# Optimization experiments

Hardware: AMD Instinct MI355X
Metric: run time of the kernel (lower is better)

## Reference

```python
import jax, jax.numpy as jnp
from jax import lax

D_MODEL = 1024
BATCH = 32
SEQ = 2048
DEPTH = 4
DEC_BATCH = 32
DEC_SEQ = 32
PAST_LEN = 1024

CHUNK = 64
HEAD_DIM = 64
ROPE_THETA = 500000.0
NORM_EPS = 1e-6
NEG_INF = -1e30
Q_BLOCK = 128
A_HEADS = 8
A_Q_LORA = 256
A_KV_LORA = 128
A_NOPE = 64
A_ROPE = 32
A_QK = A_NOPE + A_ROPE
A_V = 64
A_SCALE = A_QK ** -0.5
B_HEADS = 8
B_BACK_CHUNKS = 8
B_REACH = B_BACK_CHUNKS * CHUNK
B_MAX_REL = 128
C_HEADS = 16
C_KV_HEADS = 2
C_WINDOW = 128
C_ROT = HEAD_DIM // 4
HEAD_SCALE = HEAD_DIM ** -0.5
D_FF = 2816
N_EVEN = (DEPTH + 1) // 2
N_ODD = DEPTH // 2
EVEN_IN = A_Q_LORA + A_KV_LORA + A_ROPE + 3 * B_HEADS * HEAD_DIM
MIX_EVEN = A_HEADS * A_V + B_HEADS * HEAD_DIM
ODD_IN = (C_HEADS + 2 * C_KV_HEADS) * HEAD_DIM
MIX_ODD = C_HEADS * HEAD_DIM


def rms_norm(x, g):
    xf = x.astype(jnp.float32)
    y = xf * lax.rsqrt(jnp.mean(xf * xf, axis=-1, keepdims=True) + NORM_EPS)
    return (y * g.astype(jnp.float32)).astype(x.dtype)


def rope(x, pos, n_rot):
    half = n_rot // 2
    inv = ROPE_THETA ** (-jnp.arange(half, dtype=jnp.float32) / half)
    ang = pos.astype(jnp.float32)[:, None] * inv[None, :]
    cos = jnp.cos(ang)[:, None, :]
    sin = jnp.sin(ang)[:, None, :]
    xf = x.astype(jnp.float32)
    x1, x2 = xf[..., :half], xf[..., half:n_rot]
    out = jnp.concatenate([x1 * cos - x2 * sin, x2 * cos + x1 * sin, xf[..., n_rot:]], axis=-1)
    return out.astype(x.dtype)


def swiglu(x, w_gate, w_up, w_down):
    a = jnp.einsum('btd,df->btf', x, w_gate)
    b = jnp.einsum('btd,df->btf', x, w_up)
    return jnp.einsum('btf,fd->btd', jax.nn.silu(a) * b, w_down)


def attn_probs(s, mask, sink=None):
    s = jnp.where(mask, s, NEG_INF)
    if sink is not None:
        sk = jnp.broadcast_to(sink.astype(jnp.float32)[None, :, None, None], s.shape[:-1] + (1,))
        return jax.nn.softmax(jnp.concatenate([s, sk], axis=-1), axis=-1)[..., :-1]
    return jax.nn.softmax(s, axis=-1)


def mla_attend(qn, qp, k_nope, kpe, v, mask):
    b, q = qn.shape[:2]
    s = jnp.einsum('bqhd,bkhd->bhqk', qn, k_nope) + jnp.einsum('bqhd,bkd->bhqk', qp, kpe)
    p = attn_probs(s.astype(jnp.float32) * A_SCALE, mask)
    return jnp.einsum('bhqk,bkhd->bqhd', p.astype(v.dtype), v).reshape(b, q, A_HEADS * A_V)


def mla_prompt(qn, qp, k_nope, kpe, v):
    b, s_len = qn.shape[:2]
    key_chunk = jnp.arange(s_len) // CHUNK

    def one_block(i):
        start = i * Q_BLOCK
        qnb = lax.dynamic_slice_in_dim(qn, start, Q_BLOCK, axis=1)
        qpb = lax.dynamic_slice_in_dim(qp, start, Q_BLOCK, axis=1)
        q_chunk = (start + jnp.arange(Q_BLOCK)) // CHUNK
        mask = key_chunk[None, :] <= q_chunk[:, None]
        return mla_attend(qnb, qpb, k_nope, kpe, v, mask)

    out = lax.map(one_block, jnp.arange(s_len // Q_BLOCK))
    return jnp.moveaxis(out, 0, 1).reshape(b, s_len, -1)


def band_attend(q, k, v, q_pos, k_pos, rel_table):
    b, nq, h, d = q.shape
    rel = jnp.clip(q_pos[:, None] - k_pos[None, :], -B_MAX_REL, B_MAX_REL) + B_MAX_REL
    bias = rel_table.astype(jnp.float32)[:, rel]
    s = jnp.einsum('bqhd,bkhd->bhqk', q, k).astype(jnp.float32) * HEAD_SCALE + bias[None]
    p = attn_probs(s, (k_pos >= 0)[None, :])
    return jnp.einsum('bhqk,bkhd->bqhd', p.astype(v.dtype), v).reshape(b, nq, h * d)


def swa_attend(q, k, v, k_pos, sinks):
    b, nq, h, d = q.shape
    kvh = k.shape[2]
    g = h // kvh
    nk = k.shape[1]
    qg = q.reshape(b, nq, kvh, g, d)
    s = jnp.einsum('bqkgd,bskd->bkgqs', qg, k).astype(jnp.float32).reshape(b, h, nq, nk) * HEAD_SCALE
    p = attn_probs(s, (k_pos >= 0)[None, :], sinks).reshape(b, kvh, g, nq, nk)
    return jnp.einsum('bkgqs,bskd->bqkgd', p.astype(v.dtype), v).reshape(b, nq, h * d)


def sweep_chunks(attend, q, k, v, reach):
    b, s_len = q.shape[:2]
    pad = ((0, 0), (reach, 0), (0, 0), (0, 0))
    kp, vp = jnp.pad(k, pad), jnp.pad(v, pad)
    band = reach + CHUNK

    def one_chunk(c):
        start = c * CHUNK
        qc = lax.dynamic_slice_in_dim(q, start, CHUNK, axis=1)
        kc = lax.dynamic_slice_in_dim(kp, start, band, axis=1)
        vc = lax.dynamic_slice_in_dim(vp, start, band, axis=1)
        q_pos = start + jnp.arange(CHUNK)
        k_pos = start - reach + jnp.arange(band)
        return attend(qc, kc, vc, q_pos, k_pos)

    out = lax.map(one_chunk, jnp.arange(s_len // CHUNK))
    return jnp.moveaxis(out, 0, 1).reshape(b, s_len, -1)


def even_mixer(h, pos, i, w, cache):
    b, t, _ = h.shape
    proj = jnp.einsum('btd,dc->btc', h, w['even_w_in'][i])
    c0 = A_Q_LORA
    c1 = c0 + A_KV_LORA
    c2 = c1 + A_ROPE
    cq = rms_norm(proj[..., :c0], w['mla_q_norm'][i])
    ckv = rms_norm(proj[..., c0:c1], w['mla_kv_norm'][i])
    kpe = rope(proj[:, :, None, c1:c2], pos, A_ROPE)[:, :, 0, :]
    qkv_b = proj[..., c2:].reshape(b, t, 3, B_HEADS, HEAD_DIM)
    q_b, k_b, v_b = qkv_b[:, :, 0], qkv_b[:, :, 1], qkv_b[:, :, 2]
    q_a = jnp.einsum('btr,rc->btc', cq, w['mla_w_uq'][i]).reshape(b, t, A_HEADS, A_QK)
    qn = q_a[..., :A_NOPE]
    qp = rope(q_a[..., A_NOPE:], pos, A_ROPE)
    w_ukv = w['mla_w_ukv'][i]
    rel_table = w['band_rel_bias'][i]
    band_fn = lambda qc, kc, vc, qpos, kpos: band_attend(qc, kc, vc, qpos, kpos, rel_table)
    if cache is None:
        kv = jnp.einsum('btr,rc->btc', ckv, w_ukv).reshape(b, t, A_HEADS, A_NOPE + A_V)
        out_a = mla_prompt(qn, qp, kv[..., :A_NOPE], kpe, kv[..., A_NOPE:])
        out_b = sweep_chunks(band_fn, q_b, k_b, v_b, B_REACH)
        keep = min(B_REACH, t)
        new = (ckv, kpe, k_b[:, t - keep:], v_b[:, t - keep:])
    else:
        c_ckv, c_kpe, c_k, c_v = cache
        ckv_all = jnp.concatenate([c_ckv, ckv], axis=1)
        kpe_all = jnp.concatenate([c_kpe, kpe], axis=1)
        n_all = ckv_all.shape[1]
        kv = jnp.einsum('btr,rc->btc', ckv_all, w_ukv).reshape(b, n_all, A_HEADS, A_NOPE + A_V)
        out_a = mla_attend(qn, qp, kv[..., :A_NOPE], kpe_all, kv[..., A_NOPE:], jnp.ones((t, n_all), bool))
        nb = c_k.shape[1]
        k_pos = pos[0] - nb + jnp.arange(nb + t)
        out_b = band_fn(q_b, jnp.concatenate([c_k, k_b], axis=1), jnp.concatenate([c_v, v_b], axis=1), pos, k_pos)
        new = (ckv, kpe, k_b, v_b)
    out = jnp.concatenate([out_a, out_b], axis=-1)
    return jnp.einsum('btc,cd->btd', out, w['even_w_out'][i]), new


def odd_mixer(h, pos, i, w, cache):
    b, t, _ = h.shape
    proj = jnp.einsum('btd,dc->btc', h, w['odd_w_in'][i])
    nq = C_HEADS * HEAD_DIM
    nk = C_KV_HEADS * HEAD_DIM
    q = rope(proj[..., :nq].reshape(b, t, C_HEADS, HEAD_DIM), pos, C_ROT)
    k = rope(proj[..., nq:nq + nk].reshape(b, t, C_KV_HEADS, HEAD_DIM), pos, C_ROT)
    v = proj[..., nq + nk:].reshape(b, t, C_KV_HEADS, HEAD_DIM)
    sinks = w['swa_sinks'][i]
    swa_fn = lambda qc, kc, vc, qpos, kpos: swa_attend(qc, kc, vc, kpos, sinks)
    if cache is None:
        out = sweep_chunks(swa_fn, q, k, v, C_WINDOW)
        keep = min(C_WINDOW, t)
        new = (k[:, t - keep:], v[:, t - keep:])
    else:
        c_k, c_v = cache
        nc = c_k.shape[1]
        k_pos = pos[0] - nc + jnp.arange(nc + t)
        out = swa_fn(q, jnp.concatenate([c_k, k], axis=1), jnp.concatenate([c_v, v], axis=1), pos, k_pos)
        new = (k, v)
    return jnp.einsum('btc,cd->btd', out, w['odd_w_out'][i]), new


def trunk(x, pos, caches, w):
    new = ([], [], [], [], [], [])
    for l in range(DEPTH):
        g = w['norm_g'][l]
        ff_a = swiglu(rms_norm(x, g[0]), w['ffn_w_gate'][l, 0], w['ffn_w_up'][l, 0], w['ffn_w_down'][l, 0])
        x = x + 0.5 * rms_norm(ff_a, g[1])
        h = rms_norm(x, g[2])
        i = l // 2
        if l % 2 == 0:
            lc = None if caches is None else (caches[0][i], caches[1][i], caches[2][i], caches[3][i])
            mix, st = even_mixer(h, pos, i, w, lc)
            for j in range(4):
                new[j].append(st[j])
        else:
            lc = None if caches is None else (caches[4][i], caches[5][i])
            mix, st = odd_mixer(h, pos, i, w, lc)
            new[4].append(st[0])
            new[5].append(st[1])
        x = x + rms_norm(mix, g[3])
        ff_b = swiglu(rms_norm(x, g[4]), w['ffn_w_gate'][l, 1], w['ffn_w_up'][l, 1], w['ffn_w_down'][l, 1])
        x = x + 0.5 * rms_norm(ff_b, g[5])
    return x, [jnp.stack(s, axis=0) for s in new]


def setup_inputs(seed: int = 0) -> dict:
    key = jax.random.key(seed)
    ks = jax.random.split(key, 22)
    nrm = lambda k, shape, s: jax.random.normal(k, shape, jnp.float32) * s
    b_cache = min(B_REACH, PAST_LEN)
    c_cache = min(C_WINDOW, PAST_LEN)
    return {
        'x_prompt': nrm(ks[0], (BATCH, SEQ, D_MODEL), 1.0),
        'x_sample': nrm(ks[1], (DEC_BATCH, DEC_SEQ, D_MODEL), 1.0),
        'cache_mla_ckv': nrm(ks[2], (N_EVEN, DEC_BATCH, PAST_LEN, A_KV_LORA), 1.0),
        'cache_mla_kpe': nrm(ks[3], (N_EVEN, DEC_BATCH, PAST_LEN, A_ROPE), 1.0),
        'cache_band_k': nrm(ks[4], (N_EVEN, DEC_BATCH, b_cache, B_HEADS, HEAD_DIM), 1.0),
        'cache_band_v': nrm(ks[5], (N_EVEN, DEC_BATCH, b_cache, B_HEADS, HEAD_DIM), 1.0),
        'cache_swa_k': nrm(ks[6], (N_ODD, DEC_BATCH, c_cache, C_KV_HEADS, HEAD_DIM), 1.0),
        'cache_swa_v': nrm(ks[7], (N_ODD, DEC_BATCH, c_cache, C_KV_HEADS, HEAD_DIM), 1.0),
        'norm_g': 1.0 + nrm(ks[8], (DEPTH, 6, D_MODEL), 0.02),
        'ffn_w_gate': nrm(ks[9], (DEPTH, 2, D_MODEL, D_FF), D_MODEL ** -0.5),
        'ffn_w_up': nrm(ks[10], (DEPTH, 2, D_MODEL, D_FF), D_MODEL ** -0.5),
        'ffn_w_down': nrm(ks[11], (DEPTH, 2, D_FF, D_MODEL), D_FF ** -0.5),
        'even_w_in': nrm(ks[12], (N_EVEN, D_MODEL, EVEN_IN), D_MODEL ** -0.5),
        'mla_q_norm': 1.0 + nrm(ks[13], (N_EVEN, A_Q_LORA), 0.02),
        'mla_w_uq': nrm(ks[14], (N_EVEN, A_Q_LORA, A_HEADS * A_QK), A_Q_LORA ** -0.5),
        'mla_kv_norm': 1.0 + nrm(ks[15], (N_EVEN, A_KV_LORA), 0.02),
        'mla_w_ukv': nrm(ks[16], (N_EVEN, A_KV_LORA, A_HEADS * (A_NOPE + A_V)), A_KV_LORA ** -0.5),
        'band_rel_bias': nrm(ks[17], (N_EVEN, B_HEADS, 2 * B_MAX_REL + 1), 0.5),
# ... rest of the reference not shown
```

## Files before the change

kernel.hip:

```cpp
#include <hip/hip_runtime.h>
#include <hip/hip_cooperative_groups.h>
#include <cstdio>
#include <cmath>
namespace cg = cooperative_groups;

#define DI __device__ __forceinline__
#define LAS __attribute__((address_space(3)))
typedef unsigned short bf16_t;
typedef short bf16x8 __attribute__((ext_vector_type(8)));
typedef float f32x4 __attribute__((ext_vector_type(4)));
typedef float f32x2 __attribute__((ext_vector_type(2)));
typedef float f32x16 __attribute__((ext_vector_type(16)));
typedef unsigned u32x4 __attribute__((ext_vector_type(4)));
typedef unsigned u32x2 __attribute__((ext_vector_type(2)));
typedef __bf16 bf2_t __attribute__((ext_vector_type(2)));

constexpr int TP = 65536, TS = 1024, T = TP + TS;
constexpr int DM = 1024, DFF = 2816;
constexpr float EPS = 1e-6f;
constexpr float LOG2E = 1.4426950408889634f;
constexpr int NPH = 1 + 4 * 12 + 1;

constexpr size_t WS_CTL = 0;
constexpr size_t WS_ROPEA = 4096;
constexpr size_t WS_ROPEC = WS_ROPEA + 2048 * 16 * 8;
constexpr size_t WS_W = WS_ROPEC + 2048 * 8 * 8;
constexpr size_t W_FFN = 8650752, W_GU = 0, W_D = 5767168;
constexpr size_t W_EVB = 8 * W_FFN, W_EV = 4128768;
constexpr size_t WE_IN = 0, WE_INV = 2097152, WE_UQ = 2621440, WE_UK = 2818048, WE_UV = 2949120, WE_OUT = 3080192;
constexpr size_t W_ODB = W_EVB + 2 * W_EV, W_OD = 2621440;
constexpr size_t WO_IN = 0, WO_INV = 1310720, WO_OUT = 1572864;
constexpr size_t W_TOTAL = W_ODB + 2 * W_OD;
constexpr size_t WS_CKVC = WS_W + W_TOTAL * 2;
constexpr size_t WS_KPEC = WS_CKVC + (size_t)(2 * 32768 * 128 + 256) * 2;
constexpr size_t WS_VTBC = WS_KPEC + (size_t)2 * 32768 * 32 * 2;
constexpr size_t WS_VTCC = WS_VTBC + (size_t)64 * 512 * 512 * 2;
constexpr size_t WS_KNC = WS_VTCC + (size_t)64 * 128 * 128 * 2;
constexpr size_t WS_VTAC = WS_KNC + (size_t)32768 * 512 * 2;
constexpr size_t WS_HO = WS_VTAC + (size_t)32768 * 512 * 2;
constexpr size_t WS_REG = WS_HO + (size_t)T * 1024 * 2;
constexpr size_t WS_P = WS_REG;
constexpr size_t WS_QA = WS_P + (size_t)T * 2048 * 2;
constexpr size_t WS_KN = WS_QA + (size_t)T * 768 * 2;
constexpr size_t WS_VTA = WS_KN + (size_t)T * 512 * 2;
constexpr size_t WS_VTB = WS_VTA + (size_t)T * 512 * 2;
constexpr size_t WS_END = WS_VTB + (size_t)T * 512 * 2;
constexpr size_t WS_HH = WS_REG;
constexpr size_t WS_RF = WS_HH + (size_t)T * 2816 * 2;
constexpr size_t WS_RM = WS_REG;
constexpr size_t WS_RSF = WS_RF + (size_t)T * 1024 * 2;
constexpr size_t WS_RSM = WS_RM + (size_t)T * 1024 * 2;
static_assert(WS_RSF + (size_t)11 * 1024 * 1024 * 2 <= WS_END, "split region");
static_assert(WS_RF + (size_t)T * 1024 * 2 <= WS_END, "ffn region");
constexpr size_t WS_BAR = WS_END;
static_assert(WS_BAR + 16384 <= (size_t)1024 * 1024 * 1024, "workspace");

constexpr size_t O_Y = 0;
constexpr size_t O_CKVP = (size_t)T * 1024;
constexpr size_t O_KPEP = O_CKVP + (size_t)2 * 32 * 2048 * 128;
constexpr size_t O_BKP = O_KPEP + (size_t)2 * 32 * 2048 * 32;
constexpr size_t O_BVP = O_BKP + (size_t)2 * 32 * 512 * 512;
constexpr size_t O_SKP = O_BVP + (size_t)2 * 32 * 512 * 512;
constexpr size_t O_SVP = O_SKP + (size_t)2 * 32 * 128 * 128;
constexpr size_t O_CKVS = O_SVP + (size_t)2 * 32 * 128 * 128;
constexpr size_t O_KPES = O_CKVS + (size_t)2 * 32 * 32 * 128;
constexpr size_t O_BKS = O_KPES + (size_t)2 * 32 * 32 * 32;
constexpr size_t O_BVS = O_BKS + (size_t)2 * 32 * 32 * 512;
constexpr size_t O_SKS = O_BVS + (size_t)2 * 32 * 32 * 512;
constexpr size_t O_SVS = O_SKS + (size_t)2 * 32 * 32 * 128;
constexpr size_t O_END = O_SVS + (size_t)2 * 32 * 32 * 128;

struct Params {
    const float* in[22];
    float* out;
    unsigned char* ws;
    double c16, c8;
    int ph_lo, ph_hi;
};

typedef const __attribute__((address_space(4))) Params* KP;
DI unsigned pk_bf16(float lo, float hi) { f32x2 v = {lo, hi}; bf2_t r = __builtin_convertvector(v, bf2_t); return __builtin_bit_cast(unsigned, r); }
DI float bf_lo(unsigned w) { return __uint_as_float(w << 16); }
DI float bf_hi(unsigned w) { return __uint_as_float(w & 0xffff0000u); }
DI float bf2f(bf16_t b) { return __uint_as_float((unsigned)b << 16); }
DI bf16_t f2bf(float f) { return (bf16_t)(pk_bf16(f, 0.f) & 0xffffu); }
DI float wave_sum(float v) {
#pragma unroll
    for (int o = 32; o; o >>= 1) v += __shfl_xor(v, o);
    return v;
}


#define XB_TMO      128
#define XB_XCNT(j)  (256  + 64 * (j))
#define XB_XSUB(j)  (1280 + 64 * (j))
#define XB_XGEN(j)  (2304 + 64 * (j))
#define XB_TOP      3328
#define XB_TOPGEN   3392
#define XCD_BAR_WORDS 3456
#define XB_SPIN_CAP (1u << 20)
DI unsigned xb_ld(unsigned* p)              { return __hip_atomic_load(p, __ATOMIC_RELAXED, __HIP_MEMORY_SCOPE_AGENT); }
DI unsigned xb_add(unsigned* p, unsigned v) { return __hip_atomic_fetch_add(p, v, __ATOMIC_RELAXED, __HIP_MEMORY_SCOPE_AGENT); }
DI unsigned xb_xcc_id() { return (unsigned)__builtin_amdgcn_s_getreg((3 << 11) | 20) & 0xFu; }
#define XB_SPIN(cond, bar) do { unsigned _sp = 0; while (cond) { __builtin_amdgcn_s_sleep(1); \
    if ((++_sp & 255u) == 0u) { if (xb_ld(&(bar)[XB_TMO])) break; if (_sp > XB_SPIN_CAP) { atomicAdd(&(bar)[XB_TMO], 1u); break; } } } } while (0)
DI void xcd_barrier_complete(unsigned* bar, unsigned x, unsigned& nloc, unsigned& nx) {
    const unsigned G = gridDim.x;
    unsigned sum, cnt, mine, sp = 0u;
// ... 217 lines not shown
    const int nl = tid & 63, kl = tid >> 6;
    float v[8];
#define TJ_LOAD(t_) do { const int batch = (t_) / per, r = (t_) % per, n0 = (r / tk) * 64, k0 = (r % tk) * 64, n = n0 + nl; \
        const float* src = j.s0; int col; \
        if (j.mode == 0) col = n < j.nvalid ? j.colbase + n : -1; \
        else if (j.mode == 1) { const int pn = n >> 8, bj = (n >> 7) & 1, jj = n & 127; if (bj) src = j.s1; col = pn * 128 + jj; } \
        else col = (n >> 6) * 128 + (n & 63) + j.colbase; \
        src += (size_t)batch * j.sstride; \
        _Pragma("unroll") for (int i = 0; i < 8; ++i) { const int k = k0 + kl + 8 * i; v[i] = 0.f; if (col >= 0 && k < j.Ks) v[i] = src[(size_t)k * j.ld + col]; } } while (0)
    if (first < nt) TJ_LOAD(first);
    for (int t = first; t < nt; t += G) {
        const int batch = t / per, r = t % per, n0 = (r / tk) * 64, k0 = (r % tk) * 64;
#pragma unroll
        for (int i = 0; i < 8; ++i) tile[(kl + 8 * i) * 65 + nl] = v[i];
        __syncthreads();
        if (t + G < nt) TJ_LOAD(t + G);
        {   const int kp = (tid & 31) * 2, nl2 = tid >> 5; bf16_t* d = j.dst + (size_t)batch * j.dstride;
#pragma unroll
            for (int i = 0; i < 4; ++i) { const int n = nl2 + 16 * i; const float v0 = tile[kp * 65 + n], v1 = tile[(kp + 1) * 65 + n];
                *(unsigned*)(d + (size_t)(n0 + n) * j.Kd + k0 + kp) = pk_bf16(v0, v1); }
        }
        __syncthreads();
    }
#undef TJ_LOAD
    rot = (rot + nt) % G;
}

DI f32x2 rope_entry(int pos, int j, double c) {
    double inv = 1.0; for (int i = 0; i < j; ++i) inv *= c;
    const double a = (double)pos * inv;
    const double k = rint(a * 0.15915494309189535);
    const double r = fma(-k, 6.283185307179586, a) - k * 2.4492935982947064e-16;
    const double r2 = r * r;
    double s = 1.0 / 121645100408832000.0, cc = 1.0 / 2432902008176640000.0;
    s = s * r2 * -1.0 + 1.0 / 355687428096000.0;  cc = cc * r2 * -1.0 + 1.0 / 6402373705728000.0;
    s = s * r2 * -1.0 + 1.0 / 1307674368000.0;    cc = cc * r2 * -1.0 + 1.0 / 20922789888000.0;
    s = s * r2 * -1.0 + 1.0 / 6227020800.0;       cc = cc * r2 * -1.0 + 1.0 / 87178291200.0;
    s = s * r2 * -1.0 + 1.0 / 39916800.0;         cc = cc * r2 * -1.0 + 1.0 / 479001600.0;
    s = s * r2 * -1.0 + 1.0 / 362880.0;           cc = cc * r2 * -1.0 + 1.0 / 3628800.0;
    s = s * r2 * -1.0 + 1.0 / 5040.0;             cc = cc * r2 * -1.0 + 1.0 / 40320.0;
    s = s * r2 * -1.0 + 1.0 / 120.0;              cc = cc * r2 * -1.0 + 1.0 / 720.0;
    s = s * r2 * -1.0 + 1.0 / 6.0;                cc = cc * r2 * -1.0 + 1.0 / 24.0;
    s = s * r2 * -1.0 + 1.0;                      cc = cc * r2 * -1.0 + 0.5;
    s = s * r;                                    cc = cc * r2 * -1.0 + 1.0;
    f32x2 o; o.x = (float)cc; o.y = (float)s; return o;
}

DI void norm_phase(const int TID, const int BID, KP p, const bf16_t* R, const bf16_t* Rs, int nsp, const float* gpost, float cmul, const float* gpre, bool first) {
    const int lane = TID & 63, gw = BID * 8 + (TID >> 6), nw = gridDim.x * 8;
    bf16_t* XB = (bf16_t*)p->out + (size_t)T * DM;
    float* YT = (float*)(p->ws + WS_HH);
    const bool lastp = !first && gpre == nullptr;
    bf16_t* H = (bf16_t*)(p->ws + WS_HO);
    for (int row0 = gw; row0 < T; row0 += 2 * nw) {
        const bool has2 = row0 + nw < T;
        int rows[2]; rows[0] = row0; rows[1] = has2 ? row0 + nw : row0;
        f32x4 xv[2][4], rv[2][4];
#pragma unroll
        for (int u = 0; u < 2; ++u) { const int row = rows[u];
            if (first) { const float* src = row < TP ? p->in[0] + (size_t)row * DM : p->in[1] + (size_t)(row - TP) * DM;
#pragma unroll
                for (int i = 0; i < 4; ++i) xv[u][i] = *(const f32x4*)(src + 4 * lane + 256 * i); }
            else {
#pragma unroll
                for (int i = 0; i < 4; ++i) { const u32x2 w = *(const u32x2*)(XB + (size_t)row * DM + 4 * lane + 256 * i); xv[u][i] = (f32x4){bf_lo(w.x), bf_hi(w.x), bf_lo(w.y), bf_hi(w.y)}; } }
            if (!first) {
                if (row < TP) {
#pragma unroll
                    for (int i = 0; i < 4; ++i) { const u32x2 w = *(const u32x2*)(R + (size_t)row * DM + 4 * lane + 256 * i); rv[u][i] = (f32x4){bf_lo(w.x), bf_hi(w.x), bf_lo(w.y), bf_hi(w.y)}; }
                } else {
#pragma unroll
                    for (int i = 0; i < 4; ++i) rv[u][i] = (f32x4){0.f, 0.f, 0.f, 0.f};
                    for (int sp = 0; sp < nsp; ++sp) {
#pragma unroll
                        for (int i = 0; i < 4; ++i) { const u32x2 w = *(const u32x2*)(Rs + ((size_t)sp * TS + (row - TP)) * DM + 4 * lane + 256 * i);
                            rv[u][i] += (f32x4){bf_lo(w.x), bf_hi(w.x), bf_lo(w.y), bf_hi(w.y)}; } }
                }
            }
        }
#pragma unroll
        for (int u = 0; u < 2; ++u) { const int row = rows[u]; const bool act = u == 0 || has2;
            if (!first) {
                float ss = 0.f;
#pragma unroll
                for (int i = 0; i < 4; ++i) ss += rv[u][i][0] * rv[u][i][0] + rv[u][i][1] * rv[u][i][1] + rv[u][i][2] * rv[u][i][2] + rv[u][i][3] * rv[u][i][3];
                ss = wave_sum(ss);
                const float rs = rsqrtf(ss * (1.0f / DM) + EPS) * cmul;
#pragma unroll
                for (int i = 0; i < 4; ++i) { const f32x4 g = *(const f32x4*)(gpost + 4 * lane + 256 * i); xv[u][i] += rv[u][i] * g * rs; }
            }
            if (act) {
                if (lastp) { float* yd = row < T / 2 ? p->out : YT;
#pragma unroll
                    for (int i = 0; i < 4; ++i) *(f32x4*)(yd + (size_t)row * DM + 4 * lane + 256 * i) = xv[u][i]; }
                else {
#pragma unroll
                    for (int i = 0; i < 4; ++i) { u32x2 w; w.x = pk_bf16(xv[u][i][0], xv[u][i][1]); w.y = pk_bf16(xv[u][i][2], xv[u][i][3]); *(u32x2*)(XB + (size_t)row * DM + 4 * lane + 256 * i) = w; } } }
            if (gpre) {
                float ss = 0.f;
#pragma unroll
                for (int i = 0; i < 4; ++i) ss += xv[u][i][0] * xv[u][i][0] + xv[u][i][1] * xv[u][i][1] + xv[u][i][2] * xv[u][i][2] + xv[u][i][3] * xv[u][i][3];
                ss = wave_sum(ss);
                const float rs = rsqrtf(ss * (1.0f / DM) + EPS);
                if (act) {
#pragma unroll
                    for (int i = 0; i < 4; ++i) { const f32x4 g = *(const f32x4*)(gpre + 4 * lane + 256 * i); const f32x4 o = xv[u][i] * g * rs;
                        u32x2 w; w.x = pk_bf16(o[0], o[1]); w.y = pk_bf16(o[2], o[3]); *(u32x2*)(H + (size_t)row * DM + 4 * lane + 256 * i) = w; } }
            }
        }
    }
}

DI void post_even(const int TID, const int BID, KP p, int i) {
    const int lane = TID & 63, gw = BID * 8 + (TID >> 6), nw = gridDim.x * 8;
    bf16_t* P = (bf16_t*)(p->ws + WS_P);
    const float* qn = p->in[13] + i * 256; const float* kvn = p->in[15] + i * 128;
    const f32x2* ropeA = (const f32x2*)(p->ws + WS_ROPEA);
    const f32x4 gq = *(const f32x4*)(qn + 4 * lane); const f32x2 gk = *(const f32x2*)(kvn + 2 * lane);
    for (int row = gw; row < T; row += nw) {
        const bool smp = row >= TP; const int rs_ = row - TP;
        const int b = smp ? (rs_ >> 5) : (row >> 11), t = smp ? (rs_ & 31) : (row & 2047), pos = smp ? 1024 + t : t, Tl = smp ? 32 : 2048;
        bf16_t* Pr = P + (size_t)row * 2048;
        const bool wout = smp || t >= 1536;
        const u32x2 wq = *(const u32x2*)(Pr + 4 * lane);
        const unsigned wk = *(const unsigned*)(Pr + 256 + 2 * lane);
        const float vpe = bf2f(Pr[384 + (lane & 31)]);
        const f32x2 cs = ropeA[pos * 16 + (lane & 15)];
        u32x4 kw = {0u, 0u, 0u, 0u}, vw = {0u, 0u, 0u, 0u};
        if (wout) { kw = *(const u32x4*)(Pr + 928 + 8 * lane); vw = *(const u32x4*)(Pr + 1440 + 8 * lane); }
        f32x4 v = {bf_lo(wq.x), bf_hi(wq.x), bf_lo(wq.y), bf_hi(wq.y)};
        float v0 = bf_lo(wk), v1 = bf_hi(wk);
        float ssq = v[0] * v[0] + v[1] * v[1] + v[2] * v[2] + v[3] * v[3], ssk = v0 * v0 + v1 * v1;
#pragma unroll
        for (int o = 32; o; o >>= 1) { ssq += __shfl_xor(ssq, o); ssk += __shfl_xor(ssk, o); }
// ... 120 lines not shown
#pragma unroll
                    for (int r = 0; r < 16; ++r) s[r] *= sl;
                }
                float m = s[0];
#pragma unroll
                for (int r = 1; r < 16; ++r) m = fmaxf(m, s[r]);
                m = fmaxf(m, __shfl_xor(m, 32));
                const float mn = fmaxf(mx[qt], m), alpha = __builtin_amdgcn_exp2f(mx[qt] - mn); mx[qt] = mn;
                float psum = 0.f;
#pragma unroll
                for (int r = 0; r < 16; ++r) { s[r] = __builtin_amdgcn_exp2f(s[r] - mn); psum += s[r]; }
                ls[qt] = ls[qt] * alpha + psum;
#pragma unroll
                for (int dt = 0; dt < 2; ++dt)
#pragma unroll
                    for (int r = 0; r < 16; ++r) O[dt][qt][r] *= alpha;
#pragma unroll
                for (int st = 0; st < 2; ++st) { u32x4 w; w.x = pk_bf16(s[8 * st], s[8 * st + 1]); w.y = pk_bf16(s[8 * st + 2], s[8 * st + 3]);
                    w.z = pk_bf16(s[8 * st + 4], s[8 * st + 5]); w.w = pk_bf16(s[8 * st + 6], s[8 * st + 7]); pf[qt][st] = __builtin_bit_cast(bf16x8, w); }
            }
#pragma unroll
            for (int qt = 0; qt < NQT; ++qt)
#pragma unroll
                for (int dt = 0; dt < 2; ++dt)
#pragma unroll
                    for (int st = 0; st < 2; ++st) O[dt][qt] = __builtin_amdgcn_mfma_f32_32x32x16_bf16(vf[dt][st], pf[qt][st], O[dt][qt], 0, 0, 0);
        }
    }
#pragma unroll
    for (int qt = 0; qt < NQT; ++qt) {
        float l = ls[qt] + __shfl_xor(ls[qt], 32);
        if (has_sink) l += __builtin_amdgcn_exp2f((qt ? sink1 : sink0) * LOG2E - mx[qt]);
        const float inv = 1.0f / l;
        bf16_t* op = (qt ? o1 : o0) + (size_t)lr * old + 4 * lh;
#pragma unroll
        for (int dt = 0; dt < 2; ++dt)
#pragma unroll
            for (int g = 0; g < 4; ++g) { u32x2 w; w.x = pk_bf16(O[dt][qt][4 * g] * inv, O[dt][qt][4 * g + 1] * inv); w.y = pk_bf16(O[dt][qt][4 * g + 2] * inv, O[dt][qt][4 * g + 3] * inv);
                *(u32x2*)(op + 32 * dt + 8 * g) = w; }
    }
}

DI int next_item(unsigned* ctr, int lane) { int id = 0; if (lane == 0) id = (int)atomicAdd(ctr, 1u); return __builtin_amdgcn_readfirstlane(id); }

DI void attn_even(const int TID, KP p, int i, LAS unsigned char* lds) {
    const int lane = TID & 63, wid = TID >> 6;
    const bf16_t* P = (const bf16_t*)(p->ws + WS_P); const bf16_t* QA = (const bf16_t*)(p->ws + WS_QA); const bf16_t* KN = (const bf16_t*)(p->ws + WS_KN);
    const bf16_t* VTA = (const bf16_t*)(p->ws + WS_VTA); const bf16_t* VTB = (const bf16_t*)(p->ws + WS_VTB);
    const bf16_t* KNC = (const bf16_t*)(p->ws + WS_KNC); const bf16_t* VTAC = (const bf16_t*)(p->ws + WS_VTAC);
    const bf16_t* KPEC = (const bf16_t*)(p->ws + WS_KPEC); const bf16_t* VTBC = (const bf16_t*)(p->ws + WS_VTBC);
    bf16_t* HO = (bf16_t*)(p->ws + WS_HO);
    LAS float* tbl = (LAS float*)(lds + wid * 1280);
    LAS bf16x8* qbuf = (LAS bf16x8*)(lds + 16384 + wid * 12288); const f32x2* ropeA = (const f32x2*)(p->ws + WS_ROPEA);
    volatile LAS int* gword = (volatile LAS int*)(lds + 131072 + 64);
    const float ascale = 0.10206207261596575f;
    ASeg sa, sb; sa.k2 = nullptr; sa.k2ld = 0; sa.k1f32 = 0; sa.kpos0 = 0; sb = sa; sb.k1 = nullptr; sb.vt = nullptr; sb.k1ld = 0; sb.vtld = 0; sb.nkeys = 0;
    const int x0 = (int)(xb_xcc_id() & 7u);
    for (int xi = 0; xi < 8; ++xi) { const int x = (x0 + xi) & 7; unsigned* ctr = (unsigned*)(p->ws + WS_CTL) + ((2 * i) * 8 + x) * 16;
    for (;;) {
        __syncthreads();
        if (TID == 0) *gword = (int)atomicAdd(ctr, 1u);
        __syncthreads();
        const int g = *gword;
        if (g >= 200) break;
        const int id = g < 64 ? 0 : (g < 68 ? 1024 + (g - 64) * 8 + wid : (g < 72 ? 1056 + (g - 68) * 8 + wid : 1088 + (g - 72) * 8 + wid));
        if (g < 64) {
          for (int part = 0; part < 2; ++part) {
            const int pr = g >> 1, gg = g & 1, c = part == 0 ? (gg ? 23 : 31) - wid : (gg ? 8 : 0) + wid, b = x + 8 * (pr >> 3), h = pr & 7; const size_t r0 = (size_t)b * 2048;
            sa.k1 = KN + r0 * 512 + h * 64; sa.k1ld = 512; sa.k1f32 = 0; sa.k2 = P + r0 * 2048 + 384; sa.k2ld = 2048; sa.vt = VTA + (size_t)(h * 64) * T + r0; sa.vtld = T; sa.nkeys = (c + 1) * 64; sa.kpos0 = 0;
            const bf16_t* q = QA + (r0 + c * 64) * 768 + h * 96; bf16_t* o = HO + (r0 + c * 64) * 1024 + h * 64;
            attn_item<2, 6, true>(q, q + 32 * 768, 768, 1, sa, sb, ascale, tbl, false, c * 64, false, 0.f, 0.f, o, o + 32 * 1024, 1024, lane, qbuf, ropeA);
          }
        } else if (id < 1056) {
            const int e = id - 1024, b = x + 8 * (e >> 3), h = e & 7; const size_t rn = (size_t)TP + b * 32;
            sa.k1 = KNC + (size_t)(b * 1024) * 512 + h * 64; sa.k1ld = 512; sa.k1f32 = 0; sa.k2 = KPEC + ((size_t)i * 32768 + b * 1024) * 32; sa.k2ld = 32;
            sa.vt = VTAC + (size_t)(h * 64) * 32768 + b * 1024; sa.vtld = 32768; sa.nkeys = 1024; sa.kpos0 = 0;
            sb.k1 = KN + rn * 512 + h * 64; sb.k1ld = 512; sb.k1f32 = 0; sb.k2 = P + rn * 2048 + 384; sb.k2ld = 2048; sb.vt = VTA + (size_t)(h * 64) * T + rn; sb.vtld = T; sb.nkeys = 32; sb.kpos0 = 0;
            const bf16_t* q = QA + rn * 768 + h * 96; bf16_t* o = HO + rn * 1024 + h * 64;
            attn_item<1, 6, false>(q, q, 768, 2, sa, sb, ascale, tbl, false, 1024, false, 0.f, 0.f, o, o, 1024, lane, qbuf, ropeA);
        } else {
            const bool smp = id < 1088; int b, h, c = 0;
            if (smp) { const int e = id - 1056; b = x + 8 * (e >> 3); h = e & 7; } else { const int e = id - 1088, r = e & 255, pr = r >> 3; c = 8 * (3 - (e >> 8)) + 7 - (r & 7); b = x + 8 * (pr >> 3); h = pr & 7; }
            const float* rel = p->in[17] + (size_t)(i * 8 + h) * 257;
            for (int j = lane; j < 257; j += 64) tbl[j] = rel[j];
            if (smp) {
                const size_t rn = (size_t)TP + b * 32;
                sa.k1 = p->in[4] + ((size_t)(i * 32 + b) * 512) * 512 + h * 64; sa.k1ld = 512; sa.k1f32 = 1; sa.k2 = nullptr; sa.k2ld = 0;
                sa.vt = VTBC + ((size_t)(i * 32 + b) * 512 + h * 64) * 512; sa.vtld = 512; sa.nkeys = 512; sa.kpos0 = 512;
                sb.k1 = P + rn * 2048 + 928 + h * 64; sb.k1ld = 2048; sb.k1f32 = 0; sb.k2 = nullptr; sb.k2ld = 0; sb.vt = VTB + (size_t)(h * 64) * T + rn; sb.vtld = T; sb.nkeys = 32; sb.kpos0 = 1024;
                const bf16_t* q = P + rn * 2048 + 416 + h * 64; bf16_t* o = HO + rn * 1024 + 512 + h * 64;
                attn_item<1, 4, false>(q, q, 2048, 2, sa, sb, 0.125f, tbl, true, 1024, false, 0.f, 0.f, o, o, 1024, lane, qbuf, ropeA);
            } else {
                const size_t r0 = (size_t)b * 2048; const int ks = (c > 8 ? c - 8 : 0) * 64;
                sa.k1 = P + (r0 + ks) * 2048 + 928 + h * 64; sa.k1ld = 2048; sa.k1f32 = 0; sa.k2 = nullptr; sa.k2ld = 0;
                sa.vt = VTB + (size_t)(h * 64) * T + r0 + ks; sa.vtld = T; sa.nkeys = (c + 1) * 64 - ks; sa.kpos0 = ks;
                const bf16_t* q = P + (r0 + c * 64) * 2048 + 416 + h * 64; bf16_t* o = HO + (r0 + c * 64) * 1024 + 512 + h * 64;
                attn_item<2, 4, true>(q, q + 32 * 2048, 2048, 1, sa, sb, 0.125f, tbl, true, c * 64, false, 0.f, 0.f, o, o + 32 * 1024, 1024, lane, qbuf, ropeA);
            }
        }
    }
    }
}

DI void attn_odd(const int TID, KP p, int i, LAS unsigned char* lds) {
    const int lane = TID & 63, wid = TID >> 6;
    const bf16_t* P = (const bf16_t*)(p->ws + WS_P); const bf16_t* VTC = (const bf16_t*)(p->ws + WS_VTB); const bf16_t* VTCC = (const bf16_t*)(p->ws + WS_VTCC);
    bf16_t* HO = (bf16_t*)(p->ws + WS_HO);
    LAS float* tbl = (LAS float*)(lds + wid * 1280);
    LAS bf16x8* qbuf = (LAS bf16x8*)(lds + 16384 + wid * 12288); const f32x2* ropeA = (const f32x2*)(p->ws + WS_ROPEA);
    volatile LAS int* gword = (volatile LAS int*)(lds + 131072 + 64);
    const float* sinks = p->in[20] + i * 16;
    ASeg sa, sb; sa.k2 = nullptr; sa.k2ld = 0; sa.k1f32 = 0; sa.kpos0 = 0; sb = sa; sb.k1 = nullptr; sb.vt = nullptr; sb.k1ld = 0; sb.vtld = 0; sb.nkeys = 0;
    const int x0 = (int)(xb_xcc_id() & 7u);
    for (int xi = 0; xi < 8; ++xi) { const int x = (x0 + xi) & 7; unsigned* ctr = (unsigned*)(p->ws + WS_CTL) + ((2 * i + 1) * 8 + x) * 16;
    for (;;) {
        __syncthreads();
        if (TID == 0) *gword = (int)atomicAdd(ctr, 1u);
        __syncthreads();
        const int g = *gword;
        if (g >= 260) break;
        const int id = g * 8 + wid;
        if (id < 32) {
            const int b = x + 8 * (id >> 3), r = id & 7, kvh = r >> 2, hq0 = kvh * 8 + (r & 3) * 2; const size_t rn = (size_t)TP + b * 32;
            sa.k1 = p->in[6] + ((size_t)(i * 32 + b) * 128) * 128 + kvh * 64; sa.k1ld = 128; sa.k1f32 = 1; sa.vt = VTCC + ((size_t)(i * 32 + b) * 128 + kvh * 64) * 128; sa.vtld = 128; sa.nkeys = 128;
            sb.k1 = P + rn * 1280 + 1024 + kvh * 64; sb.k1ld = 1280; sb.k1f32 = 0; sb.vt = VTC + (size_t)(kvh * 64) * T + rn; sb.vtld = T; sb.nkeys = 32;
            const bf16_t* q = P + rn * 1280 + hq0 * 64; bf16_t* o = HO + rn * 1024 + hq0 * 64;
            attn_item<2, 4, true>(q, q + 64, 1280, 2, sa, sb, 0.125f, tbl, false, 0, true, sinks[hq0], sinks[hq0 + 1], o, o + 64, 1024, lane, qbuf, ropeA);
        } else {
            const int e = id - 32, r = e & 511, c = 8 * (3 - (e >> 9)) + 7 - (r & 7), pr = r >> 3, b = x + 8 * (pr >> 4), hq = pr & 15, kvh = hq >> 3; const size_t r0 = (size_t)b * 2048; const int ks = (c > 2 ? c - 2 : 0) * 64;
            sa.k1 = P + (r0 + ks) * 1280 + 1024 + kvh * 64; sa.k1ld = 1280; sa.k1f32 = 0; sa.vt = VTC + (size_t)(kvh * 64) * T + r0 + ks; sa.vtld = T; sa.nkeys = (c + 1) * 64 - ks;
            const bf16_t* q = P + (r0 + c * 64) * 1280 + hq * 64; bf16_t* o = HO + (r0 + c * 64) * 1024 + hq * 64;
            attn_item<2, 4, true>(q, q + 32 * 1280, 1280, 1, sa, sb, 0.125f, tbl, false, 0, true, sinks[hq], sinks[hq], o, o + 32 * 1024, 1024, lane, qbuf, ropeA);
        }
    }
    }
}

struct GJob { const bf16_t* A; const bf16_t* Bt; bf16_t* O; int M, N, K, lda, ldb, ldc, epi; };

DI int n_gjobs(int l, int s) { if (s == 3) return 2; if (s == 5) return (l & 1) ? 0 : 5; if (s == 1 || s == 10) return 12; if (s == 7) return 5; return 1; }

DI GJob make_gjob(KP p, int l, int s, int j) {
    GJob g; unsigned char* ws = p->ws; bf16_t* W = (bf16_t*)(ws + WS_W); const int i = l >> 1; const bool odd = l & 1;
    bf16_t* HO = (bf16_t*)(ws + WS_HO); bf16_t* P = (bf16_t*)(ws + WS_P);
    bf16_t* WM = odd ? W + W_ODB + i * W_OD : W + W_EVB + i * W_EV;
    g.epi = 0;
    if (s == 0 || s == 9) { const int lf = l * 2 + (s == 9); g.A = HO; g.Bt = W + lf * W_FFN + W_GU; g.O = (bf16_t*)(ws + WS_HH); g.M = T; g.N = 2 * DFF; g.K = DM; g.lda = DM; g.ldb = DM; g.ldc = DFF; g.epi = 1; }
    else if (s == 1 || s == 10) { const int lf = l * 2 + (s == 10); g.A = (bf16_t*)(ws + WS_HH); g.Bt = W + lf * W_FFN + W_D; g.O = (bf16_t*)(ws + WS_RF); g.M = TP; g.N = DM; g.K = DFF; g.lda = DFF; g.ldb = DFF; g.ldc = DM;
        if (j > 0) { g.A += (size_t)TP * DFF + (j - 1) * 256; g.Bt += (j - 1) * 256; g.O = (bf16_t*)(ws + WS_RSF) + (size_t)(j - 1) * TS * DM; g.M = TS; g.K = 256; } }
    else if (s == 3) {
        if (j == 0) { g.A = HO; g.Bt = WM + (odd ? WO_IN : WE_IN); g.O = P; g.M = T; g.N = odd ? 1280 : 2048; g.K = DM; g.lda = DM; g.ldb = DM; g.ldc = g.N; }
        else { g.A = WM + (odd ? WO_INV : WE_INV); g.Bt = HO; g.O = (bf16_t*)(ws + WS_VTB); g.M = odd ? 256 : 512; g.N = T; g.K = DM; g.lda = DM; g.ldb = DM; g.ldc = T; }
    } else if (s == 5) {
        bf16_t* CK = (bf16_t*)(ws + WS_CKVC) + (size_t)i * 32768 * 128;
        if (j == 0) { g.A = P; g.Bt = WM + WE_UQ; g.O = (bf16_t*)(ws + WS_QA); g.M = T; g.N = 768; g.K = 256; g.lda = 2048; g.ldb = 256; g.ldc = 768; }
        else if (j == 1) { g.A = P + 256; g.Bt = WM + WE_UK; g.O = (bf16_t*)(ws + WS_KN); g.M = T; g.N = 512; g.K = 256; g.lda = 2048; g.ldb = 256; g.ldc = 512; }
        else if (j == 2) { g.A = WM + WE_UV; g.Bt = P + 256; g.O = (bf16_t*)(ws + WS_VTA); g.M = 512; g.N = T; g.K = 256; g.lda = 256; g.ldb = 2048; g.ldc = T; }
        else if (j == 3) { g.A = CK; g.Bt = WM + WE_UK; g.O = (bf16_t*)(ws + WS_KNC); g.M = 32768; g.N = 512; g.K = 256; g.lda = 128; g.ldb = 256; g.ldc = 512; }
        else { g.A = WM + WE_UV; g.Bt = CK; g.O = (bf16_t*)(ws + WS_VTAC); g.M = 512; g.N = 32768; g.K = 256; g.lda = 256; g.ldb = 128; g.ldc = 32768; }
    } else { g.A = HO; g.Bt = WM + (odd ? WO_OUT : WE_OUT); g.O = (bf16_t*)(ws + WS_RM); g.M = TP; g.N = DM; g.K = DM; g.lda = DM; g.ldb = DM; g.ldc = DM;
        if (j > 0) { g.A += (size_t)TP * DM + (j - 1) * 256; g.Bt += (j - 1) * 256; g.O = (bf16_t*)(ws + WS_RSM) + (size_t)(j - 1) * TS * DM; g.M = TS; g.K = 256; } }
    return g;
}

DI void run_gemms(const int TID, const int BID, KP p, int l, int s, LAS unsigned char* lds) {
    const int nj = n_gjobs(l, s), G = gridDim.x; int rot = 0;
    for (int j = 0; j < nj; ++j) {
        const GJob gj = make_gjob(p, l, s, j);
        pg8::Gemm g; g.A = gj.A; g.Bt = gj.Bt; g.M = gj.M; g.N = gj.N; g.K = gj.K; g.lda = gj.lda; g.ldb = gj.ldb;
        pg8::StaticOrder S; int c = BID - rot; if (c < 0) c += G; S.init(gj.M, gj.N, G, c);
        if (gj.epi == 0) { pg8::EpiStore E; E.O = gj.O; E.ldc = gj.ldc; pg8::gemm_phase(TID, lds, g, S, E); }
        else { pg8::EpiSwiGLU E; E.O = gj.O; pg8::gemm_phase(TID, lds, g, S, E); }
        rot = (rot + S.nwg) % G;
    }
// ... 18 lines not shown
    if (s == 2) norm_phase(TID, BID, p, (const bf16_t*)(p->ws + WS_RF), (const bf16_t*)(p->ws + WS_RSF), 11, g + DM, 0.5f, g + 2 * DM, false);
    else if (s == 8) norm_phase(TID, BID, p, (const bf16_t*)(p->ws + WS_RM), (const bf16_t*)(p->ws + WS_RSM), 4, g + 3 * DM, 1.0f, g + 4 * DM, false);
    else if (s == 11) norm_phase(TID, BID, p, (const bf16_t*)(p->ws + WS_RF), (const bf16_t*)(p->ws + WS_RSF), 11, g + 5 * DM, 0.5f, l < 3 ? g + 6 * DM : nullptr, false);
    else if (s == 4) { if (odd) post_odd(TID, BID, p, i); else post_even(TID, BID, p, i); }
    else if (s == 6) { if (odd) attn_odd(TID, p, i, lds); else attn_even(TID, p, i, lds); }
    else run_gemms(TID, BID, p, l, s, lds);
}

__global__ void __launch_bounds__(512, 2) mega(Params p) {
    extern __shared__ __attribute__((aligned(16))) unsigned char shm[];
    LAS unsigned char* lds = (LAS unsigned char*)shm;
    cg::grid_group grid = cg::this_grid();
    const int ph_lo = p.ph_lo, ph_hi = p.ph_hi;
    volatile LAS unsigned* stw = (volatile LAS unsigned*)(lds + 131072);
    if (threadIdx.x < 4) stw[threadIdx.x] = 0u;
    __syncthreads();
    for (int ph = ph_lo; ph < ph_hi; ++ph) {
        KP kp = (KP)__builtin_amdgcn_kernarg_segment_ptr();
        asm volatile("" : "+s"(kp));
        int TID = threadIdx.x, BID = blockIdx.x;
        asm volatile("" : "+v"(TID)); asm volatile("" : "+s"(BID));
        if (ph == 0) phase0(TID, BID, kp, lds);
        else if (ph == NPH - 1) {
            const f32x4* src = (const f32x4*)(kp->ws + WS_HH); f32x4* dst = (f32x4*)kp->out;
            for (size_t e = (size_t)(T / 2) * DM / 4 + (size_t)BID * 512 + TID; e < (size_t)T * DM / 4; e += (size_t)gridDim.x * 512) dst[e] = src[e];
        }
        else run_step(TID, BID, kp, (ph - 1) / 12, (ph - 1) % 12, lds);
        const bool empty_step = ph > 0 && ph < NPH - 1 && ((ph - 1) % 12) == 5 && (((ph - 1) / 12) & 1);
        if (ph + 1 < ph_hi && !empty_step) {
            unsigned* bar = (unsigned*)(kp->ws + WS_BAR);
            if (ph == 0) { grid.sync(); if (threadIdx.x == 0) (void)xb_add(&bar[XB_XCNT(xb_xcc_id())], 1u); }
            else xcd_barrier(bar, stw);
        }
    }
}

#ifndef N_LAUNCH_MODE
#define N_LAUNCH_MODE 1
#endif

extern "C" void kernel_launch(void* const* d_in, const int* in_sizes, int n_in, void* d_out, int out_size, void* d_ws, size_t ws_size, hipStream_t stream) {
    constexpr size_t kDynLds = 131072 + 16;
    static int grid_blocks = 0;
    if (!grid_blocks) {
        int dev = 0, cus = 0, per_cu = 0;
        (void)hipGetDevice(&dev);
        (void)hipDeviceGetAttribute(&cus, hipDeviceAttributeMultiprocessorCount, dev);
        (void)hipFuncSetAttribute((const void*)mega, hipFuncAttributeMaxDynamicSharedMemorySize, (int)kDynLds);
        if (hipOccupancyMaxActiveBlocksPerMultiprocessor(&per_cu, (const void*)mega, 512, kDynLds) != hipSuccess || per_cu < 1) per_cu = 1;
        (void)hipGetLastError();
        grid_blocks = cus * 1;
        if (n_in != 22 || (size_t)out_size != O_END || ws_size < WS_END) fprintf(stderr, "kernel_launch: unexpected sizes n_in %d out %d ws %zu (need %zu)\n", n_in, out_size, ws_size, (size_t)WS_END);
    }
    (void)hipMemsetAsync((char*)d_ws + WS_CTL, 0, 4096, stream);
    (void)hipMemsetAsync((char*)d_ws + WS_BAR, 0, 16384, stream);
    Params p{};
    for (int i = 0; i < 22; ++i) p.in[i] = (const float*)d_in[i];
    p.out = (float*)d_out; p.ws = (unsigned char*)d_ws;
    p.c16 = std::pow(500000.0, -1.0 / 16.0); p.c8 = std::pow(500000.0, -1.0 / 8.0);
#if N_LAUNCH_MODE
    p.ph_lo = 0; p.ph_hi = NPH;
    void* args[] = {&p};
    hipError_t e = hipLaunchCooperativeKernel((const void*)mega, dim3(grid_blocks), dim3(512), args, kDynLds, stream);
    if (e != hipSuccess) fprintf(stderr, "cooperative launch failed: %s (grid %d)\n", hipGetErrorString(e), grid_blocks);
#else
    for (int ph = 0; ph < NPH; ++ph) {
        p.ph_lo = ph; p.ph_hi = ph + 1;
        void* args[] = {&p};
        hipError_t e = hipLaunchCooperativeKernel((const void*)mega, dim3(grid_blocks), dim3(512), args, kDynLds, stream);
        if (e != hipSuccess) { fprintf(stderr, "launch failed: %s\n", hipGetErrorString(e)); break; }
    }
#endif
}
```

Measured before the change: 14.31 ms.

## Switch attention work queues to per-wave atomic claiming and merge memsets

The attention phases stop claiming work per block through two __syncthreads and an LDS broadcast. Each wave now claims its own item with next_item on the atomic counter, which removes block-wide barriers between items. MLA items are split back to one item per wave instead of a two-part block item. The control words move next to the barrier area so a single memset clears both, and the norm phase processes one row per iteration instead of two. Finer claiming improves load balance but adds more atomic traffic, and single-row norm loses some memory-level parallelism.

```diff
diff --git a/kernel.hip b/kernel.hip
--- a/kernel.hip
+++ b/kernel.hip
@@ -21,7 +21,7 @@
 constexpr float LOG2E = 1.4426950408889634f;
 constexpr int NPH = 1 + 4 * 12 + 1;
 
-constexpr size_t WS_CTL = 0;
+constexpr size_t WS_CTL_OLD = 0;
 constexpr size_t WS_ROPEA = 4096;
 constexpr size_t WS_ROPEC = WS_ROPEA + 2048 * 16 * 8;
 constexpr size_t WS_W = WS_ROPEC + 2048 * 8 * 8;
@@ -53,7 +53,8 @@
 static_assert(WS_RSF + (size_t)11 * 1024 * 1024 * 2 <= WS_END, "split region");
 static_assert(WS_RF + (size_t)T * 1024 * 2 <= WS_END, "ffn region");
 constexpr size_t WS_BAR = WS_END;
-static_assert(WS_BAR + 16384 <= (size_t)1024 * 1024 * 1024, "workspace");
+constexpr size_t WS_CTL = WS_BAR + 16384;
+static_assert(WS_CTL + 4096 <= (size_t)1024 * 1024 * 1024, "workspace");
 
 constexpr size_t O_Y = 0;
 constexpr size_t O_CKVP = (size_t)T * 1024;
@@ -377,12 +378,14 @@
     float* YT = (float*)(p->ws + WS_HH);
     const bool lastp = !first && gpre == nullptr;
     bf16_t* H = (bf16_t*)(p->ws + WS_HO);
-    for (int row0 = gw; row0 < T; row0 += 2 * nw) {
-        const bool has2 = row0 + nw < T;
-        int rows[2]; rows[0] = row0; rows[1] = has2 ? row0 + nw : row0;
-        f32x4 xv[2][4], rv[2][4];
-#pragma unroll
-        for (int u = 0; u < 2; ++u) { const int row = rows[u];
+    constexpr int NR = 1;
+    for (int row0 = gw; row0 < T; row0 += NR * nw) {
+        int rows[NR]; bool has[NR];
+#pragma unroll
+        for (int u = 0; u < NR; ++u) { has[u] = row0 + u * nw < T; rows[u] = has[u] ? row0 + u * nw : row0; }
+        f32x4 xv[NR][4], rv[NR][4];
+#pragma unroll
+        for (int u = 0; u < NR; ++u) { const int row = rows[u];
             if (first) { const float* src = row < TP ? p->in[0] + (size_t)row * DM : p->in[1] + (size_t)(row - TP) * DM;
 #pragma unroll
                 for (int i = 0; i < 4; ++i) xv[u][i] = *(const f32x4*)(src + 4 * lane + 256 * i); }
@@ -404,7 +407,7 @@
             }
         }
 #pragma unroll
-        for (int u = 0; u < 2; ++u) { const int row = rows[u]; const bool act = u == 0 || has2;
+        for (int u = 0; u < NR; ++u) { const int row = rows[u]; const bool act = has[u];
             if (!first) {
                 float ss = 0.f;
 #pragma unroll
@@ -631,25 +634,18 @@
     bf16_t* HO = (bf16_t*)(p->ws + WS_HO);
     LAS float* tbl = (LAS float*)(lds + wid * 1280);
     LAS bf16x8* qbuf = (LAS bf16x8*)(lds + 16384 + wid * 12288); const f32x2* ropeA = (const f32x2*)(p->ws + WS_ROPEA);
-    volatile LAS int* gword = (volatile LAS int*)(lds + 131072 + 64);
     const float ascale = 0.10206207261596575f;
     ASeg sa, sb; sa.k2 = nullptr; sa.k2ld = 0; sa.k1f32 = 0; sa.kpos0 = 0; sb = sa; sb.k1 = nullptr; sb.vt = nullptr; sb.k1ld = 0; sb.vtld = 0; sb.nkeys = 0;
     const int x0 = (int)(xb_xcc_id() & 7u);
     for (int xi = 0; xi < 8; ++xi) { const int x = (x0 + xi) & 7; unsigned* ctr = (unsigned*)(p->ws + WS_CTL) + ((2 * i) * 8 + x) * 16;
     for (;;) {
-        __syncthreads();
-        if (TID == 0) *gword = (int)atomicAdd(ctr, 1u);
-        __syncthreads();
-        const int g = *gword;
-        if (g >= 200) break;
-        const int id = g < 64 ? 0 : (g < 68 ? 1024 + (g - 64) * 8 + wid : (g < 72 ? 1056 + (g - 68) * 8 + wid : 1088 + (g - 72) * 8 + wid));
-        if (g < 64) {
-          for (int part = 0; part < 2; ++part) {
-            const int pr = g >> 1, gg = g & 1, c = part == 0 ? (gg ? 23 : 31) - wid : (gg ? 8 : 0) + wid, b = x + 8 * (pr >> 3), h = pr & 7; const size_t r0 = (size_t)b * 2048;
+        const int id = next_item(ctr, lane);
+        if (id >= 2112) break;
+        if (id < 1024) {
+            const int r = id & 255, c = 8 * (3 - (id >> 8)) + 7 - (r & 7), pr = r >> 3, b = x + 8 * (pr >> 3), h = pr & 7; const size_t r0 = (size_t)b * 2048;
             sa.k1 = KN + r0 * 512 + h * 64; sa.k1ld = 512; sa.k1f32 = 0; sa.k2 = P + r0 * 2048 + 384; sa.k2ld = 2048; sa.vt = VTA + (size_t)(h * 64) * T + r0; sa.vtld = T; sa.nkeys = (c + 1) * 64; sa.kpos0 = 0;
             const bf16_t* q = QA + (r0 + c * 64) * 768 + h * 96; bf16_t* o = HO + (r0 + c * 64) * 1024 + h * 64;
             attn_item<2, 6, true>(q, q + 32 * 768, 768, 1, sa, sb, ascale, tbl, false, c * 64, false, 0.f, 0.f, o, o + 32 * 1024, 1024, lane, qbuf, ropeA);
-          }
         } else if (id < 1056) {
             const int e = id - 1024, b = x + 8 * (e >> 3), h = e & 7; const size_t rn = (size_t)TP + b * 32;
             sa.k1 = KNC + (size_t)(b * 1024) * 512 + h * 64; sa.k1ld = 512; sa.k1f32 = 0; sa.k2 = KPEC + ((size_t)i * 32768 + b * 1024) * 32; sa.k2ld = 32;
@@ -687,18 +683,13 @@
     bf16_t* HO = (bf16_t*)(p->ws + WS_HO);
     LAS float* tbl = (LAS float*)(lds + wid * 1280);
     LAS bf16x8* qbuf = (LAS bf16x8*)(lds + 16384 + wid * 12288); const f32x2* ropeA = (const f32x2*)(p->ws + WS_ROPEA);
-    volatile LAS int* gword = (volatile LAS int*)(lds + 131072 + 64);
     const float* sinks = p->in[20] + i * 16;
     ASeg sa, sb; sa.k2 = nullptr; sa.k2ld = 0; sa.k1f32 = 0; sa.kpos0 = 0; sb = sa; sb.k1 = nullptr; sb.vt = nullptr; sb.k1ld = 0; sb.vtld = 0; sb.nkeys = 0;
     const int x0 = (int)(xb_xcc_id() & 7u);
     for (int xi = 0; xi < 8; ++xi) { const int x = (x0 + xi) & 7; unsigned* ctr = (unsigned*)(p->ws + WS_CTL) + ((2 * i + 1) * 8 + x) * 16;
     for (;;) {
-        __syncthreads();
-        if (TID == 0) *gword = (int)atomicAdd(ctr, 1u);
-        __syncthreads();
-        const int g = *gword;
-        if (g >= 260) break;
-        const int id = g * 8 + wid;
+        const int id = next_item(ctr, lane);
+        if (id >= 2080) break;
         if (id < 32) {
             const int b = x + 8 * (id >> 3), r = id & 7, kvh = r >> 2, hq0 = kvh * 8 + (r & 3) * 2; const size_t rn = (size_t)TP + b * 32;
             sa.k1 = p->in[6] + ((size_t)(i * 32 + b) * 128) * 128 + kvh * 64; sa.k1ld = 128; sa.k1f32 = 1; sa.vt = VTCC + ((size_t)(i * 32 + b) * 128 + kvh * 64) * 128; sa.vtld = 128; sa.nkeys = 128;
@@ -823,8 +814,7 @@
         grid_blocks = cus * 1;
         if (n_in != 22 || (size_t)out_size != O_END || ws_size < WS_END) fprintf(stderr, "kernel_launch: unexpected sizes n_in %d out %d ws %zu (need %zu)\n", n_in, out_size, ws_size, (size_t)WS_END);
     }
-    (void)hipMemsetAsync((char*)d_ws + WS_CTL, 0, 4096, stream);
-    (void)hipMemsetAsync((char*)d_ws + WS_BAR, 0, 16384, stream);
+    (void)hipMemsetAsync((char*)d_ws + WS_BAR, 0, 16384 + 4096, stream);
     Params p{};
     for (int i = 0; i < 22; ++i) p.in[i] = (const float*)d_in[i];
     p.out = (float*)d_out; p.ws = (unsigned char*)d_ws;
```

Measured after the change: 14.21 ms. No clear change (-0.6%).
